# Kernel optimization log

Measured on AMD Instinct MI355X. Metric: run time of the kernel, lower is better.

The kernel has to match this reference:

```python
"""Hybrid bidirectional encoder trunk (Hymba-style parallel head groups), DEPTH post-norm DeepNorm layers.

Each layer:
  p = x @ w_in   (single combined projection, columns = [rg_x 512 | rg_gate 512 | q 512 | k 128 | v 128])
  RG-LRU group : centred width-4 depthwise conv -> bidirectional RG-LRU (separate gates/decay per direction, summed) * gelu(rg_gate)
  attention group: banded windowed GQA (|i-j| <= 128), T5 relative bias (shared table), per-head sink logit
  mix = [rms(rg_out)*g_rg | rms(attn_out)*g_attn] @ w_out
  x = LayerNorm(alpha*x + mix)
  x = LayerNorm(alpha*x + ConvFFN(x)),  ConvFFN = W_down(gelu(dwconv3(x W_g)) * (x W_u))
Inputs : x_prompt (BATCH, SEQ, D_MODEL), x_sample (DEC_BATCH, DEC_SEQ, D_MODEL), stacked per-layer weights.
Outputs: (y_prompt (BATCH, SEQ, D_MODEL), y_sample (DEC_BATCH, DEC_SEQ, D_MODEL)).
"""
import math
import jax, jax.numpy as jnp
from jax import lax
import numpy as np

D_MODEL = 1024
BATCH = 16
SEQ = 2048
DEPTH = 4
DEC_BATCH = 2
DEC_SEQ = 16384

RG_WIDTH = 512
RG_BLOCKS = 8
RG_BLOCK = RG_WIDTH // RG_BLOCKS
RG_CONV = 4
RG_CONV_LEFT = 2
RG_C = 8.0
N_HEADS = 8
N_KV_HEADS = 2
HEAD_DIM = 64
Q_GROUP = N_HEADS // N_KV_HEADS
ATTN_WIDTH = N_HEADS * HEAD_DIM
KV_WIDTH = N_KV_HEADS * HEAD_DIM
WINDOW = 128
BLOCK = 128
N_BUCKETS = 32
MAX_DISTANCE = 128
D_FF = 2816
FFN_CONV = 3
FFN_CONV_LEFT = 1
MIX_WIDTH = RG_WIDTH + ATTN_WIDTH
IN_COLS = 2 * RG_WIDTH + ATTN_WIDTH + 2 * KV_WIDTH
SPLITS = (RG_WIDTH, 2 * RG_WIDTH, 2 * RG_WIDTH + ATTN_WIDTH, 2 * RG_WIDTH + ATTN_WIDTH + KV_WIDTH)
ALPHA = (2 * DEPTH) ** 0.25
BETA = (8 * DEPTH) ** -0.25
LN_EPS = 1e-5
RMS_EPS = 1e-6
NEG = -1e30


def layer_norm(x, g, b):
    xf = x.astype(jnp.float32)
    mu = jnp.mean(xf, axis=-1, keepdims=True)
    var = jnp.mean(jnp.square(xf - mu), axis=-1, keepdims=True)
    y = (xf - mu) * lax.rsqrt(var + LN_EPS) * g.astype(jnp.float32) + b.astype(jnp.float32)
    return y.astype(x.dtype)


def rms_norm(x, g):
    xf = x.astype(jnp.float32)
    y = xf * lax.rsqrt(jnp.mean(xf * xf, axis=-1, keepdims=True) + RMS_EPS) * g.astype(jnp.float32)
    return y.astype(x.dtype)


def depthwise_conv(x, w, b, left):
    k_width = w.shape[0]
    s = x.shape[1]
    xp = jnp.pad(x, ((0, 0), (left, k_width - 1 - left), (0, 0)))
    y = b
    for k in range(k_width):
        y = y + xp[:, k:k + s] * w[k]
    return y


def _combine(left, right):
    a_l, b_l = left
    a_r, b_r = right
    return a_l * a_r, a_r * b_l + b_r


def linear_scan(a, b, reverse):
    _, h = lax.associative_scan(_combine, (a, b), reverse=reverse, axis=1)
    return h


def rglru_bidir(xr, wa, ba, wx, bx, lam):
    bsz, s, _ = xr.shape
    xb = xr.reshape(bsz, s, RG_BLOCKS, RG_BLOCK)
    ga = jnp.einsum('bsnc,enco->ebsno', xb, wa).reshape(2, bsz, s, RG_WIDTH) + ba[:, None, None, :]
    gx = jnp.einsum('bsnc,enco->ebsno', xb, wx).reshape(2, bsz, s, RG_WIDTH) + bx[:, None, None, :]
    r = jax.nn.sigmoid(ga.astype(jnp.float32))
    i = jax.nn.sigmoid(gx.astype(jnp.float32))
    log_a = -RG_C * r * jax.nn.softplus(-lam.astype(jnp.float32))[:, None, None, :]
    a = jnp.exp(log_a)
    bterm = jnp.sqrt(-jnp.expm1(2.0 * log_a)) * (i * xr.astype(jnp.float32)[None])
    h_fwd = linear_scan(a[0], bterm[0], reverse=False)
    h_bwd = linear_scan(a[1], bterm[1], reverse=True)
    return h_fwd + h_bwd


def _band_structure():
    i = np.arange(BLOCK)[:, None]
    c = np.arange(3 * BLOCK)[None, :]
    rel = (c - BLOCK) - i
    half = N_BUCKETS // 2
    exact = half // 2
    n = np.abs(rel)
    large = exact + (np.log(np.maximum(n, 1) / exact) / np.log(MAX_DISTANCE / exact) * (half - exact)).astype(np.int32)
    large = np.minimum(large, half - 1)
    bucket = np.where(n < exact, n, large) + (rel > 0).astype(np.int32) * half
    return bucket.astype(np.int32), n <= WINDOW


def windowed_attention(q, k, v, sink, band_bias, band_mask):
    bsz, s = q.shape[0], q.shape[1]
    nb = s // BLOCK
    qb = q.reshape(bsz, nb, BLOCK, N_KV_HEADS, Q_GROUP, HEAD_DIM)

    def windows(t):
        tp = jnp.pad(t, ((0, 0), (BLOCK, BLOCK), (0, 0), (0, 0)))
        tp = tp.reshape(bsz, nb + 2, BLOCK, N_KV_HEADS, HEAD_DIM)
        return jnp.concatenate([tp[:, :-2], tp[:, 1:-1], tp[:, 2:]], axis=2)

    kw = windows(k)
    vw = windows(v)
    scale = 1.0 / math.sqrt(HEAD_DIM)
    sc = jnp.einsum('bnqhgd,bnkhd->bnhgqk', qb, kw).astype(jnp.float32) * scale
    sc = sc + band_bias.astype(jnp.float32).reshape(N_KV_HEADS, Q_GROUP, BLOCK, 3 * BLOCK)
    key_pos = np.arange(nb)[:, None] * BLOCK + np.arange(3 * BLOCK)[None, :] - BLOCK
    valid = ((key_pos >= 0) & (key_pos < s))[:, None, :] & band_mask[None]
    sc = jnp.where(valid[None, :, None, None], sc, NEG)
    sink_f = sink.astype(jnp.float32).reshape(N_KV_HEADS, Q_GROUP)[:, :, None, None]
    m = jnp.maximum(jnp.max(sc, axis=-1, keepdims=True), sink_f)
    p = jnp.exp(sc - m)
    denom = jnp.sum(p, axis=-1, keepdims=True) + jnp.exp(sink_f - m)
    p = (p / denom).astype(vw.dtype)
    o = jnp.einsum('bnhgqk,bnkhd->bnqhgd', p, vw)
    return o.reshape(bsz, s, ATTN_WIDTH).astype(q.dtype)


def hybrid_mixer(x, w_in, rg_conv_w, rg_conv_b, rg_wa, rg_ba, rg_wx, rg_bx, rg_lambda,
                 attn_sink, band_bias, band_mask, norm_rg_g, norm_attn_g, w_out):
    bsz, s, _ = x.shape
    proj = x @ w_in
    xr, yr, q, k, v = jnp.split(proj, SPLITS, axis=-1)
    xr = depthwise_conv(xr, rg_conv_w, rg_conv_b, RG_CONV_LEFT)
    h = rglru_bidir(xr, rg_wa, rg_ba, rg_wx, rg_bx, rg_lambda)
    rg_out = (h * jax.nn.gelu(yr.astype(jnp.float32))).astype(x.dtype)
    attn_out = windowed_attention(q.reshape(bsz, s, N_HEADS, HEAD_DIM),
                                  k.reshape(bsz, s, N_KV_HEADS, HEAD_DIM),
                                  v.reshape(bsz, s, N_KV_HEADS, HEAD_DIM),
                                  attn_sink, band_bias, band_mask)
    mix = jnp.concatenate([rms_norm(rg_out, norm_rg_g), rms_norm(attn_out, norm_attn_g)], axis=-1)
    return mix @ w_out


def conv_ffn(x, ffn_w_in, ffn_conv_w, ffn_conv_b, ffn_w_out):
    g, u = jnp.split(x @ ffn_w_in, 2, axis=-1)
    g = depthwise_conv(g, ffn_conv_w, ffn_conv_b, FFN_CONV_LEFT)
    return (jax.nn.gelu(g) * u) @ ffn_w_out


def run_trunk(x, w_in, rg_conv_w, rg_conv_b, rg_wa, rg_ba, rg_wx, rg_bx, rg_lambda,
              attn_sink, rel_bias, norm_rg_g, norm_attn_g, w_out, ln1_g, ln1_b,
              ffn_w_in, ffn_conv_w, ffn_conv_b, ffn_w_out, ln2_g, ln2_b):
    buckets, band_mask = _band_structure()
    band_bias = jnp.transpose(rel_bias[buckets], (2, 0, 1))
    for l in range(DEPTH):
        mix = hybrid_mixer(x, w_in[l], rg_conv_w[l], rg_conv_b[l], rg_wa[l], rg_ba[l], rg_wx[l], rg_bx[l],
                           rg_lambda[l], attn_sink[l], band_bias, band_mask, norm_rg_g[l], norm_attn_g[l], w_out[l])
        x = layer_norm(ALPHA * x + mix, ln1_g[l], ln1_b[l])
        f = conv_ffn(x, ffn_w_in[l], ffn_conv_w[l], ffn_conv_b[l], ffn_w_out[l])
        x = layer_norm(ALPHA * x + f, ln2_g[l], ln2_b[l])
    return x


def setup_inputs(seed: int = 0) -> dict:
    key = jax.random.key(seed)
    ks = jax.random.split(key, 24)
    f32 = jnp.float32
    nrm = lambda k, shape, s: jax.random.normal(k, shape, f32) * s
    x_prompt = jax.random.normal(ks[0], (BATCH, SEQ, D_MODEL), f32)
    x_sample = jax.random.normal(ks[1], (DEC_BATCH, DEC_SEQ, D_MODEL), f32)
    w_in = nrm(ks[2], (DEPTH, D_MODEL, IN_COLS), D_MODEL ** -0.5)
    w_in = w_in.at[..., SPLITS[3]:].multiply(BETA)
    rg_conv_w = nrm(ks[3], (DEPTH, RG_CONV, RG_WIDTH), RG_CONV ** -0.5)
    rg_conv_b = nrm(ks[4], (DEPTH, RG_WIDTH), 0.01)
    rg_wa = nrm(ks[5], (DEPTH, 2, RG_BLOCKS, RG_BLOCK, RG_BLOCK), RG_BLOCK ** -0.5)
    rg_ba = nrm(ks[6], (DEPTH, 2, RG_WIDTH), 0.01)
    rg_wx = nrm(ks[7], (DEPTH, 2, RG_BLOCKS, RG_BLOCK, RG_BLOCK), RG_BLOCK ** -0.5)
    rg_bx = nrm(ks[8], (DEPTH, 2, RG_WIDTH), 0.01)
    a_c = jax.random.uniform(ks[9], (DEPTH, 2, RG_WIDTH), f32, minval=0.9, maxval=0.999)
    a0 = a_c ** (1.0 / RG_C)
    rg_lambda = jnp.log(a0) - jnp.log1p(-a0)
    attn_sink = nrm(ks[10], (DEPTH, N_HEADS), 0.5)
    rel_bias = nrm(ks[11], (N_BUCKETS, N_HEADS), 0.2)
    norm_rg_g = 1.0 + nrm(ks[12], (DEPTH, RG_WIDTH), 0.02)
    norm_attn_g = 1.0 + nrm(ks[13], (DEPTH, ATTN_WIDTH), 0.02)
    w_out = nrm(ks[14], (DEPTH, MIX_WIDTH, D_MODEL), BETA * MIX_WIDTH ** -0.5)
    ln1_g = 1.0 + nrm(ks[15], (DEPTH, D_MODEL), 0.02)
    ln1_b = nrm(ks[16], (DEPTH, D_MODEL), 0.02)
    ffn_w_in = nrm(ks[17], (DEPTH, D_MODEL, 2 * D_FF), BETA * D_MODEL ** -0.5)
    ffn_conv_w = nrm(ks[18], (DEPTH, FFN_CONV, D_FF), FFN_CONV ** -0.5)
    ffn_conv_b = nrm(ks[19], (DEPTH, D_FF), 0.01)
    ffn_w_out = nrm(ks[20], (DEPTH, D_FF, D_MODEL), BETA * D_FF ** -0.5)
    ln2_g = 1.0 + nrm(ks[21], (DEPTH, D_MODEL), 0.02)
    ln2_b = nrm(ks[22], (DEPTH, D_MODEL), 0.02)
    return {'x_prompt': x_prompt, 'x_sample': x_sample, 'w_in': w_in, 'rg_conv_w': rg_conv_w,
            'rg_conv_b': rg_conv_b, 'rg_wa': rg_wa, 'rg_ba': rg_ba, 'rg_wx': rg_wx, 'rg_bx': rg_bx,
            'rg_lambda': rg_lambda, 'attn_sink': attn_sink, 'rel_bias': rel_bias, 'norm_rg_g': norm_rg_g,
            'norm_attn_g': norm_attn_g, 'w_out': w_out, 'ln1_g': ln1_g, 'ln1_b': ln1_b,
            'ffn_w_in': ffn_w_in, 'ffn_conv_w': ffn_conv_w, 'ffn_conv_b': ffn_conv_b,
            'ffn_w_out': ffn_w_out, 'ln2_g': ln2_g, 'ln2_b': ln2_b}


def reference(x_prompt, x_sample, w_in, rg_conv_w, rg_conv_b, rg_wa, rg_ba, rg_wx, rg_bx, rg_lambda,
              attn_sink, rel_bias, norm_rg_g, norm_attn_g, w_out, ln1_g, ln1_b,
              ffn_w_in, ffn_conv_w, ffn_conv_b, ffn_w_out, ln2_g, ln2_b):
    y_prompt = run_trunk(x_prompt, w_in, rg_conv_w, rg_conv_b, rg_wa, rg_ba, rg_wx, rg_bx, rg_lambda,
                         attn_sink, rel_bias, norm_rg_g, norm_attn_g, w_out, ln1_g, ln1_b,
                         ffn_w_in, ffn_conv_w, ffn_conv_b, ffn_w_out, ln2_g, ln2_b)
    y_sample = run_trunk(x_sample, w_in, rg_conv_w, rg_conv_b, rg_wa, rg_ba, rg_wx, rg_bx, rg_lambda,
                         attn_sink, rel_bias, norm_rg_g, norm_attn_g, w_out, ln1_g, ln1_b,
                         ffn_w_in, ffn_conv_w, ffn_conv_b, ffn_w_out, ln2_g, ln2_b)
    return (y_prompt, y_sample)
```

## Files before the change

kernel.hip:

```cpp
#include <hip/hip_runtime.h>
#include <hip/hip_cooperative_groups.h>
#include <cstdio>
#include <cstdint>
namespace cg = cooperative_groups;
namespace pg8 {
#define PG8_LAS __attribute__((address_space(3)))
typedef unsigned short bf16_t;
typedef short bf16x8 __attribute__((ext_vector_type(8)));
typedef float f32x4 __attribute__((ext_vector_type(4)));
typedef unsigned u32x4 __attribute__((ext_vector_type(4)));
constexpr int BM = 256, BK = 64, HALF = 128, HTB = HALF * BK * 2  , STAGE_BYTES = 8 * HTB, NXCD = 8, WGM = 8;

__host__ __device__ __forceinline__ int lds_byte(int r, int c) { const int st = (r >> 4) * 2 + (c >> 5), rr = r & 15, cc = c & 31, ob = rr * 64 + cc * 2; return st * 1024 + (ob ^ (((ob >> 9) & 1) << 5)); }
__host__ __device__ __forceinline__ void stage_rc(int b, int& R, int& C) { const int st = b / 1024, sb = b % 1024, swz = sb ^ (((sb >> 9) & 1) << 5); R = (st >> 1) * 16 + swz / 64; C = (st & 1) * 32 + (swz % 64) / 2; }
__host__ __device__ __forceinline__ int perm32(int rho) { const int n = rho >> 4, i = rho & 15; return 8 * (i >> 2) + 4 * n + (i & 3); }

struct Unit { int pm, pn; };
struct Gemm { const bf16_t* A; const bf16_t* Bt; int M, N, K, lda; };

struct StaticOrder {
    int nM, nN, nwg, G, c;
    __host__ __device__ void init(int M, int N, int G_, int c_) { nM = M / BM; nN = N / BM; nwg = nM * nN; G = G_; c = c_; }
    __host__ __device__ bool next(int i, Unit& u) const {
        const long L = (long)i * G + c; if (L >= nwg) return false;
        int wgid = (int)L; { const int q = nwg / NXCD, r = nwg % NXCD, xcd = wgid % NXCD, off = wgid / NXCD; wgid = (xcd < r ? xcd * (q + 1) : r * (q + 1) + (xcd - r) * q) + off; }
        const int nig = WGM * nN, gid = wgid / nig, fm = gid * WGM, gsz = (nM - fm) < WGM ? (nM - fm) : WGM;
        u.pm = fm + ((wgid % nig) % gsz); u.pn = (wgid % nig) / gsz; return true;
    }
    __device__ __forceinline__ void a_ready(const Unit&) const {}
    __device__ __forceinline__ void done(const Unit&) const {}
};

__device__ __forceinline__ unsigned cvt_pk_bf16(float lo, float hi) { unsigned r; asm volatile("v_cvt_pk_bf16_f32 %0, %1, %2" : "=v"(r) : "v"(lo), "v"(hi)); return r; }
typedef float f32x2 __attribute__((ext_vector_type(2)));
__device__ __forceinline__ f32x2 gelu_pk(f32x2 v) {
    const f32x2 av = __builtin_elementwise_abs(v), d = av * 0.2316418882f + 1.0f;
    f32x2 t; t.x = __builtin_amdgcn_rcpf(d.x); t.y = __builtin_amdgcn_rcpf(d.y);
    f32x2 q = t * 0.5307027145f + (-0.7265760135f); q = q * t + 0.7107068705f; q = q * t + (-0.142248368f); q = q * t + 0.127414796f; q = q * t;
    const f32x2 s = (v * v) * (-0.72134752044f);
    f32x2 e; e.x = __builtin_amdgcn_exp2f(s.x); e.y = __builtin_amdgcn_exp2f(s.y);
    const f32x2 m = v * (q * e), r = v - m;
    f32x2 o; o.x = v.x < 0.f ? m.x : r.x; o.y = v.y < 0.f ? m.y : r.y; return o;
}

template <int ACT  > struct EpiBf16 {
    static constexpr bool PERM = true, AFTER_DRAIN = false; static_assert(ACT == 0 || ACT == 1, "EpiBf16: ACT is 0 (none) or 1 (gelu_pk)");
    bf16_t* O; int ldc; const float* bias; int split_cols; size_t split_stride; float scale0;
    __device__ __forceinline__ void operator()(const f32x4 (&acc)[2][2][4][2], const Unit& u, int wr, int wc, int fr, int fq) const {
        const int row0 = u.pm * BM + wr * 64 + fr; int colt = u.pn * BM; bf16_t* base = O;
        float sc = 1.f; if (split_cols) { const int t = colt / split_cols; base += (size_t)t * split_stride; colt -= t * split_cols; if (t == 0) sc = scale0; }
        const int col0 = colt + wc * 32 + 8 * fq, bcol0 = u.pn * BM + wc * 32 + 8 * fq;
        f32x4 bv[2][2];
#pragma unroll
        for (int bj = 0; bj < 2; ++bj)
#pragma unroll
            for (int n = 0; n < 2; ++n) bv[bj][n] = bias ? *(const f32x4*)(bias + bcol0 + bj * HALF + 4 * n) : (f32x4){0.f, 0.f, 0.f, 0.f};
#pragma unroll
        for (int ai = 0; ai < 2; ++ai)
#pragma unroll
            for (int m = 0; m < 4; ++m) { bf16_t* rowp = base + (size_t)(row0 + ai * HALF + m * 16) * ldc + col0;
#pragma unroll
                for (int bj = 0; bj < 2; ++bj) { f32x4 v0 = acc[ai][bj][m][0] + bv[bj][0], v1 = acc[ai][bj][m][1] + bv[bj][1];
                    if (ACT == 1) { f32x2 a = gelu_pk((f32x2){v0[0], v0[1]}), b = gelu_pk((f32x2){v0[2], v0[3]}), c = gelu_pk((f32x2){v1[0], v1[1]}), d = gelu_pk((f32x2){v1[2], v1[3]});
                        v0 = (f32x4){a.x, a.y, b.x, b.y}; v1 = (f32x4){c.x, c.y, d.x, d.y}; }
                    v0 = v0 * sc; v1 = v1 * sc; u32x4 w; w.x = cvt_pk_bf16(v0[0], v0[1]); w.y = cvt_pk_bf16(v0[2], v0[3]); w.z = cvt_pk_bf16(v1[0], v1[1]); w.w = cvt_pk_bf16(v1[2], v1[3]);
                    *(u32x4*)(rowp + bj * HALF) = w; } }
    }
};
template <class Epi, class Sched, bool ALIGN_EPI = false, bool SP2 = false>
__device__ __forceinline__ void gemm_phase(PG8_LAS unsigned char* lds, const Gemm g, const Sched& S, const Epi& E) {
    int tid_ = threadIdx.x; asm volatile("" : "+v"(tid_)); const int tid = tid_, wid = __builtin_amdgcn_readfirstlane(tid >> 6), lane = tid & 63, wr = wid >> 2, wc = wid & 3, fr = lane & 15, fq = lane >> 4;
    const int K = g.K, nt = K / BK;
    unsigned voffA[2], voffB[2];
#pragma unroll
    for (int i = 0; i < 2; ++i) { int R, C; stage_rc(tid * 16 + i * 8192, R, C); const int Rb = Epi::PERM ? ((R & ~31) + perm32(R & 31)) : R;
        voffA[i] = (unsigned)(R * g.lda + C) * 2u; voffB[i] = (unsigned)(Rb * K + C) * 2u; }
    const size_t kstep = (size_t)(BK * 2);
    const size_t hstep = (size_t)HALF * K * 2;
    const size_t tstep = 2 * hstep; const size_t hstepA = (size_t)HALF * g.lda * 2, tstepA = 2 * hstepA;
    const unsigned ldsw = (unsigned)wid * 1024u;
    const int aoff = lds_byte(wr * 64 + fr, fq * 8), boff = lds_byte(wc * 32 + fr, fq * 8);
#define PG8_SA(b, h) (((b) * 2 + (h)) * HTB)
#define PG8_SB(b, h) ((4 + (b) * 2 + (h)) * HTB)
#define PG8_STAGE(bufoff, gbase, voff) do { _Pragma("unroll") for (int _i = 0; _i < 2; ++_i) \
        __builtin_amdgcn_global_load_lds((const unsigned*)((const char*)(gbase) + (voff)[_i]), (PG8_LAS unsigned*)(lds + (bufoff) + ldsw + _i * 8192), 16, 0, 0); } while (0)
#define PG8_LDA(dst, b, h) do { _Pragma("unroll") for (int m = 0; m < 4; ++m) _Pragma("unroll") for (int k = 0; k < 2; ++k) dst[m][k] = *(const PG8_LAS bf16x8*)(lds + PG8_SA(b, h) + aoff + m * 2048 + k * 1024); } while (0)
#define PG8_LDB(dst, b, h) do { _Pragma("unroll") for (int n = 0; n < 2; ++n) _Pragma("unroll") for (int k = 0; k < 2; ++k) dst[n][k] = *(const PG8_LAS bf16x8*)(lds + PG8_SB(b, h) + boff + n * 2048 + k * 1024); } while (0)
#define PG8_MMA(ai, bj, At, Bt) do { __builtin_amdgcn_s_setprio(1); _Pragma("unroll") for (int m = 0; m < 4; ++m) _Pragma("unroll") for (int n = 0; n < 2; ++n) _Pragma("unroll") for (int k = 0; k < 2; ++k) \
        acc[ai][bj][m][n] = __builtin_amdgcn_mfma_f32_16x16x32_bf16(Bt[n][k], At[m][k], acc[ai][bj][m][n], 0, 0, 0); __builtin_amdgcn_s_setprio(0); } while (0)
#define PG8_WAIT_V(n) asm volatile("s_waitcnt vmcnt(" #n ")" ::: "memory")
#define PG8_WAIT_L(n) asm volatile("s_waitcnt lgkmcnt(" #n ")" ::: "memory")
#define PG8_BAR __builtin_amdgcn_s_barrier()
#define PG8_SCHED __builtin_amdgcn_sched_barrier(0)
    Unit cur, nxt; int ui = 0;
    if (!S.next(0, cur)) return;
    f32x4 acc[2][2][4][2];
#pragma unroll
    for (int a = 0; a < 2; ++a)
#pragma unroll
        for (int b = 0; b < 2; ++b)
#pragma unroll
            for (int m = 0; m < 4; ++m)
#pragma unroll
                for (int n = 0; n < 2; ++n) acc[a][b][m][n] = (f32x4){0.f, 0.f, 0.f, 0.f};
    bf16x8 At[4][2], B0[2][2], B1[2][2];
    const char* cA = (const char*)g.A + (size_t)cur.pm * tstepA; const char* cB = (const char*)g.Bt + (size_t)cur.pn * tstep;
    S.a_ready(cur);
    if constexpr (SP2) {
        PG8_STAGE(PG8_SB(0, 0), cB, voffB); PG8_STAGE(PG8_SB(0, 1), cB + hstep, voffB); PG8_STAGE(PG8_SA(0, 0), cA, voffA); PG8_STAGE(PG8_SA(0, 1), cA + hstepA, voffA);
        if (wr == 1) PG8_BAR;
        PG8_WAIT_V(2); PG8_BAR;
        PG8_STAGE(PG8_SB(1, 0), cB + kstep, voffB); PG8_STAGE(PG8_SA(1, 0), cA + kstep, voffA); PG8_STAGE(PG8_SB(1, 1), cB + hstep + kstep, voffB);
        PG8_WAIT_V(6); PG8_BAR;
    } else {
        PG8_STAGE(PG8_SB(0, 0), cB, voffB); PG8_STAGE(PG8_SA(0, 0), cA, voffA); PG8_STAGE(PG8_SB(0, 1), cB + hstep, voffB); PG8_STAGE(PG8_SA(0, 1), cA + hstepA, voffA);
        if (wr == 1) PG8_BAR;
        PG8_WAIT_V(4); PG8_BAR;
        PG8_STAGE(PG8_SB(1, 0), cB + kstep, voffB); PG8_STAGE(PG8_SA(1, 0), cA + kstep, voffA); PG8_STAGE(PG8_SB(1, 1), cB + hstep + kstep, voffB);
        PG8_WAIT_V(6); PG8_BAR;
    }
    for (;;) {
        const bool has_next = S.next(ui + 1, nxt);
        const char* nA = has_next ? (const char*)g.A + (size_t)nxt.pm * tstepA : cA; const char* nB = has_next ? (const char*)g.Bt + (size_t)nxt.pn * tstep : cB;
        for (int t = 0; t < nt; t += 2) {
            const bool last = (t == nt - 2);
            const char* a1 = cA + (size_t)(t + 1) * kstep;
            const char* a2 = last ? nA : cA + (size_t)(t + 2) * kstep; const char* b2 = last ? nB : cB + (size_t)(t + 2) * kstep;
            const char* a3 = a2 + kstep; const char* b3 = b2 + kstep;
            if (last && has_next) S.a_ready(nxt);
            if constexpr (SP2) {
            PG8_LDB(B0, 0, 0); PG8_LDB(B1, 0, 1); PG8_SCHED; PG8_LDA(At, 0, 0); PG8_STAGE(PG8_SA(1, 1), a1 + hstepA, voffA);
            PG8_WAIT_V(8); PG8_WAIT_L(0); PG8_BAR; PG8_MMA(0, 0, At, B0); PG8_MMA(0, 1, At, B1); PG8_BAR; PG8_SCHED;
            PG8_LDA(At, 0, 1); PG8_STAGE(PG8_SB(0, 0), b2, voffB); PG8_STAGE(PG8_SB(0, 1), b2 + hstep, voffB); PG8_STAGE(PG8_SA(0, 0), a2, voffA);
            PG8_WAIT_V(8); PG8_WAIT_L(0); PG8_BAR; PG8_MMA(1, 0, At, B0); PG8_MMA(1, 1, At, B1); PG8_BAR; PG8_SCHED;
            PG8_LDB(B0, 1, 0); PG8_LDB(B1, 1, 1); PG8_SCHED; PG8_LDA(At, 1, 0); PG8_STAGE(PG8_SA(0, 1), a2 + hstepA, voffA);
            PG8_WAIT_V(8); PG8_WAIT_L(0); PG8_BAR; PG8_MMA(0, 0, At, B0); PG8_MMA(0, 1, At, B1); PG8_BAR; PG8_SCHED;
            PG8_LDA(At, 1, 1); PG8_STAGE(PG8_SB(1, 0), b3, voffB); PG8_STAGE(PG8_SB(1, 1), b3 + hstep, voffB); PG8_STAGE(PG8_SA(1, 0), a3, voffA);
            PG8_WAIT_V(8); PG8_WAIT_L(0); PG8_BAR; PG8_MMA(1, 0, At, B0); PG8_MMA(1, 1, At, B1); PG8_BAR; PG8_SCHED;
            } else {
            PG8_LDB(B0, 0, 0); PG8_SCHED; PG8_LDA(At, 0, 0); PG8_STAGE(PG8_SA(1, 1), a1 + hstepA, voffA);
            PG8_WAIT_L(8); PG8_BAR; PG8_WAIT_L(0); PG8_MMA(0, 0, At, B0); PG8_BAR; PG8_SCHED;
            PG8_LDB(B1, 0, 1); PG8_STAGE(PG8_SB(0, 0), b2, voffB);
            PG8_BAR; PG8_WAIT_L(0); PG8_MMA(0, 1, At, B1); PG8_BAR;
            PG8_LDA(At, 0, 1); PG8_STAGE(PG8_SA(0, 0), a2, voffA);
            PG8_BAR; PG8_WAIT_L(0); PG8_MMA(1, 0, At, B0); PG8_BAR; PG8_SCHED;
            PG8_STAGE(PG8_SB(0, 1), b2 + hstep, voffB);
            PG8_WAIT_V(6); PG8_BAR; PG8_MMA(1, 1, At, B1); PG8_BAR;
            PG8_LDB(B0, 1, 0); PG8_SCHED; PG8_LDA(At, 1, 0); PG8_STAGE(PG8_SA(0, 1), a2 + hstepA, voffA);
            PG8_WAIT_L(8); PG8_BAR; PG8_WAIT_L(0); PG8_MMA(0, 0, At, B0); PG8_BAR; PG8_SCHED;
            PG8_LDB(B1, 1, 1); PG8_STAGE(PG8_SB(1, 0), b3, voffB);
            PG8_BAR; PG8_WAIT_L(0); PG8_MMA(0, 1, At, B1); PG8_BAR;
            PG8_LDA(At, 1, 1); PG8_STAGE(PG8_SA(1, 0), a3, voffA);
            PG8_BAR; PG8_WAIT_L(0); PG8_MMA(1, 0, At, B0); PG8_BAR; PG8_SCHED;
            PG8_STAGE(PG8_SB(1, 1), b3 + hstep, voffB);
            PG8_WAIT_V(6); PG8_BAR; PG8_MMA(1, 1, At, B1); PG8_BAR;
            }
        }
        if constexpr (ALIGN_EPI) { if (wr == 0) PG8_BAR; }
        if constexpr (!Epi::AFTER_DRAIN) { E(acc, cur, wr, wc, fr, fq); S.done(cur); }
        if (!has_next) break;
#pragma unroll
        for (int a = 0; a < 2; ++a)
// ... 21 lines not shown
#undef PG8_BAR
#undef PG8_SCHED
}
}
#define LAS __attribute__((address_space(3)))
typedef unsigned short bf16;
typedef short bf16x8 __attribute__((ext_vector_type(8)));
typedef float f32x4 __attribute__((ext_vector_type(4)));
typedef unsigned v4u __attribute__((ext_vector_type(4)));
typedef unsigned v2u __attribute__((ext_vector_type(2)));

constexpr int NTOK = 65536, NPROMPT = 32768, DM = 1024, NPROJ = 1792, DFF = 2816, NGU = 5632, DEPTH = 4;
constexpr float ALPHA = 1.681792830507429f;
constexpr size_t MiB = 1u << 20;
constexpr size_t WS_C8 = 1 * MiB;
constexpr size_t WS_W = 2 * MiB;
constexpr size_t W_IN_E = (size_t)NPROJ * DM, W_OUT_E = (size_t)DM * DM, W_FI_E = (size_t)NGU * DM, W_FO_E = (size_t)DM * DFF, W_G_E = 2 * 2 * 8 * 64 * 64;
constexpr size_t W_LAYER_E = W_IN_E + W_OUT_E + W_FI_E + W_FO_E + W_G_E;
constexpr size_t WS_AGG = 92 * MiB;
constexpr size_t WS_CARRY = 100 * MiB;
constexpr size_t WS_XB = 128 * MiB;
constexpr size_t WS_PROJ = 256 * MiB;
constexpr size_t WS_GU = 256 * MiB;
constexpr size_t WS_H = 608 * MiB;
static_assert(WS_W + W_LAYER_E * 2 * DEPTH <= WS_AGG, "weights fit");
static_assert(WS_PROJ + (size_t)NTOK * NPROJ * 2 <= WS_H && WS_GU + (size_t)(NTOK / 2) * NGU * 2 <= WS_H && WS_H + (size_t)NTOK * DFF * 2 <= 1024 * MiB, "ws map");
constexpr int LDS_BYTES = 147456;

struct Params {
  const float* in[23];
  float* out;
  unsigned char* ws;
};

__device__ __forceinline__ unsigned f2bf(float f) { unsigned u = __builtin_bit_cast(unsigned, f); return (u + 0x7fffu + ((u >> 16) & 1u)) >> 16; }
__device__ __forceinline__ unsigned pk2(float lo, float hi) { return pg8::cvt_pk_bf16(lo, hi); }
__device__ __forceinline__ float bf2f(unsigned v) { return __builtin_bit_cast(float, v << 16); }
__device__ __forceinline__ float bflo(unsigned w) { return __builtin_bit_cast(float, w << 16); }
__device__ __forceinline__ float bfhi(unsigned w) { return __builtin_bit_cast(float, w & 0xffff0000u); }
__device__ __forceinline__ float fast_sigmoid(float x) { return __builtin_amdgcn_rcpf(1.0f + __builtin_amdgcn_exp2f(-1.4426950408889634f * x)); }
__device__ __forceinline__ float gelu_tanh(float x) { const float u = x * (1.5957691216057308f + 0.0713548162726f * x * x); return x * fast_sigmoid(u); }
__device__ __forceinline__ void seq_bounds(int t, int& s0, int& s1) { if (t < NPROMPT) { s0 = t & ~2047; s1 = s0 + 2048; } else { s0 = NPROMPT + ((t - NPROMPT) & ~16383); s1 = s0 + 16384; } }
__device__ __forceinline__ float wave_sum(float v) {
#pragma unroll
  for (int o = 1; o < 64; o <<= 1) v += __shfl_xor(v, o);
  return v;
}

namespace pg8 {
struct EpiProj {
  static constexpr bool PERM = true, AFTER_DRAIN = false;
  bf16_t* O; int ldc; int g_lo, g_hi;
  __device__ __forceinline__ void operator()(const f32x4 (&acc)[2][2][4][2], const Unit& u, int wr, int wc, int fr, int fq) const {
    const int row0 = u.pm * BM + wr * 64 + fr; const int col0 = u.pn * BM + wc * 32 + 8 * fq;
    const bool act = (u.pn >= g_lo && u.pn < g_hi);
#pragma unroll
    for (int ai = 0; ai < 2; ++ai)
#pragma unroll
      for (int m = 0; m < 4; ++m) { bf16_t* rowp = O + (size_t)(row0 + ai * HALF + m * 16) * ldc + col0;
#pragma unroll
        for (int bj = 0; bj < 2; ++bj) { f32x4 v0 = acc[ai][bj][m][0], v1 = acc[ai][bj][m][1];
          if (act) {
#pragma unroll
            for (int e = 0; e < 4; ++e) { v0[e] = gelu_tanh(v0[e]); v1[e] = gelu_tanh(v1[e]); } }
          u32x4 w; w.x = cvt_pk_bf16(v0[0], v0[1]); w.y = cvt_pk_bf16(v0[2], v0[3]); w.z = cvt_pk_bf16(v1[0], v1[1]); w.w = cvt_pk_bf16(v1[2], v1[3]);
          *(u32x4*)(rowp + bj * HALF) = w; } }
  }
};
struct EpiRes {
  static constexpr bool PERM = false, AFTER_DRAIN = false;
  const float* base0; const float* base1; float* out; float alpha;
  __device__ __forceinline__ void operator()(const f32x4 (&acc)[2][2][4][2], const Unit& u, int wr, int wc, int fr, int fq) const {
    const int col0 = u.pn * BM + wc * 32 + 4 * fq;
#pragma unroll
    for (int ai = 0; ai < 2; ++ai)
#pragma unroll
      for (int m = 0; m < 4; ++m) { const int row = u.pm * BM + ai * HALF + wr * 64 + m * 16 + fr; const float* b = row < NPROMPT ? base0 : base1; const size_t off = (size_t)row * DM + col0;
#pragma unroll
        for (int bj = 0; bj < 2; ++bj)
#pragma unroll
          for (int n = 0; n < 2; ++n) { const f32x4 bs = *(const f32x4*)(b + off + bj * HALF + n * 16); *(f32x4*)(out + off + bj * HALF + n * 16) = bs * alpha + acc[ai][bj][m][n]; } }
  }
};
}

__device__ __forceinline__ void p0_transpose_item(const float* W, int K, int N, bf16* WT, float* scr, int item, int lane) {
  const int nblk = N / 32, kb = item / nblk, nb = item % nblk, k0 = 64 * kb, n0 = 32 * nb;
#pragma unroll 8
  for (int i = 0; i < 32; ++i) { const int kk = 2 * i + (lane >> 5); scr[kk * 33 + (lane & 31)] = W[(size_t)(k0 + kk) * N + n0 + (lane & 31)]; }
  asm volatile("s_waitcnt vmcnt(0) lgkmcnt(0)" ::: "memory");
  const int c = lane & 7;
#pragma unroll
  for (int j = 0; j < 4; ++j) { const int n = (lane >> 3) + 8 * j; const float* s = scr + (8 * c) * 33 + n;
    v4u o; o.x = pk2(s[0 * 33], s[1 * 33]); o.y = pk2(s[2 * 33], s[3 * 33]); o.z = pk2(s[4 * 33], s[5 * 33]); o.w = pk2(s[6 * 33], s[7 * 33]);
    *(v4u*)(WT + (size_t)(n0 + n) * K + k0 + 8 * c) = o; }
  asm volatile("s_waitcnt lgkmcnt(0)" ::: "memory");
}

__device__ __forceinline__ void p0_prologue(const Params& p, unsigned char* lds, int gw, int NGW, int lane, int wave) {
  float* scr = (float*)(lds + wave * 16384);
  bf16* Wb = (bf16*)(p.ws + WS_W);
  constexpr int I_IN = (DM / 64) * (NPROJ / 32), I_OUT = (DM / 64) * (DM / 32), I_FI = (DM / 64) * (NGU / 32), I_FO = (DFF / 64) * (DM / 32), I_G = 64;
  constexpr int I_LAYER = I_IN + I_OUT + I_FI + I_FO + I_G;
  for (int it = gw; it < I_LAYER * DEPTH; it += NGW) {
    const int l = it / I_LAYER; int r = it % I_LAYER;
    bf16* wl = Wb + (size_t)l * W_LAYER_E;
    if (r < I_IN) { p0_transpose_item(p.in[2] + (size_t)l * DM * NPROJ, DM, NPROJ, wl, scr, r, lane); continue; } r -= I_IN;
    if (r < I_OUT) { p0_transpose_item(p.in[14] + (size_t)l * DM * DM, DM, DM, wl + W_IN_E, scr, r, lane); continue; } r -= I_OUT;
    if (r < I_FI) { p0_transpose_item(p.in[17] + (size_t)l * DM * NGU, DM, NGU, wl + W_IN_E + W_OUT_E, scr, r, lane); continue; } r -= I_FI;
    if (r < I_FO) { p0_transpose_item(p.in[20] + (size_t)l * DFF * DM, DFF, DM, wl + W_IN_E + W_OUT_E + W_FI_E, scr, r, lane); continue; } r -= I_FO;
    {
      const int ty = r >> 5, e = (r >> 4) & 1, n = (r >> 1) & 7, item = r & 1;
      const float* src = (ty == 0 ? p.in[5] : p.in[7]) + (size_t)((l * 2 + e) * 8 + n) * 4096;
      bf16* dst = wl + W_IN_E + W_OUT_E + W_FI_E + W_FO_E + (size_t)(((e * 2 + ty) * 8) + n) * 4096;
      p0_transpose_item(src, 64, 64, dst, scr, item, lane);
    }
  }
  bf16* XB = (bf16*)(p.ws + WS_XB);
  for (int m = gw; m < NTOK; m += NGW) {
    const float* src = (m < NPROMPT) ? p.in[0] + (size_t)m * DM : p.in[1] + (size_t)(m - NPROMPT) * DM;
    const f32x4* xr = (const f32x4*)src + lane;
    v2u* o = (v2u*)(XB + (size_t)m * DM) + lane;
#pragma unroll
    for (int j = 0; j < 4; ++j) { const f32x4 v = xr[64 * j]; v2u w; w.x = pk2(v.x, v.y); w.y = pk2(v.z, v.w); o[64 * j] = w; }
  }
  float* c8 = (float*)(p.ws + WS_C8);
  for (int i = gw * 64 + lane; i < DEPTH * 2 * 512; i += NGW * 64) c8[i] = 8.0f * log1pf(expf(-p.in[9][i]));
}

__device__ __forceinline__ void ln_rows(float* X, bf16* XB, const float* gam, const float* bet, int gw, int NGW, int lane) {
  f32x4 gv[4], bv[4];
#pragma unroll
  for (int j = 0; j < 4; ++j) { gv[j] = ((const f32x4*)gam)[lane + 64 * j]; bv[j] = ((const f32x4*)bet)[lane + 64 * j]; }
  for (int m = gw; m < NTOK; m += NGW) {
    f32x4* xr = (f32x4*)(X + (size_t)m * DM) + lane;
    f32x4 v[4]; float s = 0.f;
#pragma unroll
    for (int j = 0; j < 4; ++j) { v[j] = xr[64 * j]; s += (v[j].x + v[j].y) + (v[j].z + v[j].w); }
    const float mean = wave_sum(s) * (1.f / DM); float s2 = 0.f;
#pragma unroll
    for (int j = 0; j < 4; ++j) { v[j] = v[j] - mean; s2 += (v[j].x * v[j].x + v[j].y * v[j].y) + (v[j].z * v[j].z + v[j].w * v[j].w); }
    const float rstd = 1.f / sqrtf(wave_sum(s2) * (1.f / DM) + 1e-5f);
    v2u* o8 = (v2u*)(XB + (size_t)m * DM) + lane;
#pragma unroll
    for (int j = 0; j < 4; ++j) { const f32x4 y = v[j] * rstd * gv[j] + bv[j]; xr[64 * j] = y; v2u w; w.x = pk2(y.x, y.y); w.y = pk2(y.z, y.w); o8[64 * j] = w; }
  }
}

constexpr int XCS = 520;
template <bool FINAL, int E>
__device__ __forceinline__ void rg_dir(const Params& p, const bf16* XC, int l, int chunk, int wave, int fr, int g, int nb, f32x4 (&hs)[4]) {
  const bf16* gT = (const bf16*)(p.ws + WS_W) + (size_t)l * W_LAYER_E + W_IN_E + W_OUT_E + W_FI_E + W_FO_E;
  const float* c8t = (const float*)(p.ws + WS_C8);
  {
    const int ch = 64 * wave + 16 * nb + fr;
    f32x4 ga[4], gx[4];
#pragma unroll
    for (int mb = 0; mb < 4; ++mb) { ga[mb] = (f32x4){0.f, 0.f, 0.f, 0.f}; gx[mb] = (f32x4){0.f, 0.f, 0.f, 0.f}; }
    const bf16* wa = gT + ((size_t)((E * 2 + 0) * 8 + wave) * 64 + 16 * nb + fr) * 64 + 8 * g;
    const bf16* wx = wa + 8 * 4096;
#pragma unroll
    for (int ks = 0; ks < 2; ++ks) {
      const bf16x8 Ba = *(const bf16x8*)(wa + 32 * ks), Bx = *(const bf16x8*)(wx + 32 * ks);
#pragma unroll
      for (int mb = 0; mb < 4; ++mb) {
        const bf16x8 A = *(const bf16x8*)(XC + (16 * mb + fr) * XCS + 64 * wave + 32 * ks + 8 * g);
        ga[mb] = __builtin_amdgcn_mfma_f32_16x16x32_bf16(A, Ba, ga[mb], 0, 0, 0);
        gx[mb] = __builtin_amdgcn_mfma_f32_16x16x32_bf16(A, Bx, gx[mb], 0, 0, 0);
      }
    }
    const float ba = p.in[6][(l * 2 + E) * 512 + ch], bx = p.in[8][(l * 2 + E) * 512 + ch], c8 = c8t[(l * 2 + E) * 512 + ch];
#pragma unroll
    for (int mb = 0; mb < 4; ++mb)
#pragma unroll
      for (int j = 0; j < 4; ++j) {
        const float r = fast_sigmoid(ga[mb][j] + ba), ii = fast_sigmoid(gx[mb][j] + bx);
        const float la = -c8 * r;
        const float a = __builtin_amdgcn_exp2f(1.4426950408889634f * la);
        const float y = 2.0f * la;
        const float poly = -y * (1.0f + y * (0.5f + y * (0.16666667f + y * (0.041666668f + y * (0.008333334f + y * 0.0013888889f)))));
        const float om = (y > -0.3f) ? poly : (1.0f - a * a);
        const float xcv = bf2f(XC[(16 * mb + 4 * g + j) * XCS + ch]);
        ga[mb][j] = a; gx[mb][j] = __builtin_amdgcn_sqrtf(om) * ii * xcv;
      }
    float Hc = 0.f, Ac = 1.f;
    if (FINAL) Hc = ((const float*)(p.ws + WS_CARRY))[((size_t)chunk * 2 + E) * 512 + ch];
#pragma unroll
    for (int mbi = 0; mbi < 4; ++mbi) {
      const int mb = (E == 0) ? mbi : 3 - mbi;
      float P = 1.f, Hl = 0.f, hl[4], pl[4];
#pragma unroll
      for (int ji = 0; ji < 4; ++ji) { const int j = (E == 0) ? ji : 3 - ji; Hl = ga[mb][j] * Hl + gx[mb][j]; P *= ga[mb][j]; hl[j] = Hl; pl[j] = P; }
// ... 176 lines not shown
      { v4u t; t.x = pk2(S[0][0], S[0][1]); t.y = pk2(S[0][2], S[0][3]); t.z = pk2(S[1][0], S[1][1]); t.w = pk2(S[1][2], S[1][3]);
        const bf16x8 P = __builtin_bit_cast(bf16x8, t);
#pragma unroll
        for (int db = 0; db < 4; ++db) O[qb][db] = __builtin_amdgcn_mfma_f32_16x16x32_bf16(Vf[db], P, O[qb][db], 0, 0, 0); }
    }
    }
  }
#pragma unroll
  for (int qb = 0; qb < 4; ++qb) { float L = lsum[qb]; L += __shfl_xor(L, 16); L += __shfl_xor(L, 32); const float inv = 1.0f / L; float s = 0.f;
#pragma unroll
    for (int db = 0; db < 4; ++db) { O[qb][db] = O[qb][db] * inv; s += (O[qb][db][0] * O[qb][db][0] + O[qb][db][1] * O[qb][db][1]) + (O[qb][db][2] * O[qb][db][2] + O[qb][db][3] * O[qb][db][3]); }
    s += __shfl_xor(s, 16); s += __shfl_xor(s, 32);
    if (g == 0) SSQ[(16 * qb + fr) * 8 + wave] = s; }
  __syncthreads();
  if (tid < 64) { float s = 0.f;
#pragma unroll
    for (int w8 = 0; w8 < 8; ++w8) s += SSQ[tid * 8 + w8];
    RSTD[tid] = 1.0f / sqrtf(s * (1.0f / 512.0f) + 1e-6f); }
  __syncthreads();
#pragma unroll
  for (int qb = 0; qb < 4; ++qb) { const float r = RSTD[16 * qb + fr];
#pragma unroll
    for (int db = 0; db < 4; ++db) { const int ch = 64 * h + 16 * db + 4 * g; const f32x4 gv = *(const f32x4*)(p.in[13] + (size_t)l * 512 + ch);
      const f32x4 o = O[qb][db] * r * gv; v2u w; w.x = pk2(o[0], o[1]); w.y = pk2(o[2], o[3]);
      *(v2u*)(proj + (size_t)(q0 + 16 * qb + fr) * NPROJ + 1024 + ch) = w; } }
}

__device__ __forceinline__ void attn_bias_table(const Params& p, unsigned char* lds, int tid) {
  float* BIAS = (float*)(lds + 36864);
  for (int idx = tid; idx < 8 * 257; idx += 512) { const int hh = idx / 257, r = idx % 257 - 128; const int n = r < 0 ? -r : r; int b;
    if (n < 8) b = n; else { const int k = 31 - __clz((n * n) >> 6); b = 8 + k; if (b > 15) b = 15; }
    if (r > 0) b += 16;
    BIAS[hh * 260 + r + 128] = p.in[11][b * 8 + hh]; }
}

__device__ __forceinline__ void ffn_gate_rows(const Params& p, int l, int r0, int nrows, int gtid, int nthreads) {
  const bf16* gu = (const bf16*)(p.ws + WS_GU); bf16* H = (bf16*)(p.ws + WS_H);
  const float* cw = p.in[18] + (size_t)l * 3 * DFF; const float* cb = p.in[19] + (size_t)l * DFF;
  const int total = nrows * (DFF / 8);
  for (int idx = gtid; idx < total; idx += nthreads) {
    const int rr = idx / (DFF / 8), c0 = (idx % (DFF / 8)) * 8, row = r0 + rr;
    int s0, s1; seq_bounds(row, s0, s1);
    const bf16* gp = gu + (size_t)rr * NGU + c0;
    const v4u gm = *(const v4u*)gp, uu = *(const v4u*)(gp + DFF);
    v4u gl = (v4u){0u, 0u, 0u, 0u}, gr = (v4u){0u, 0u, 0u, 0u};
    if (row > s0) gl = *(const v4u*)(gp - NGU);
    if (row + 1 < s1) gr = *(const v4u*)(gp + NGU);
    float o[8];
    const unsigned gmw[4] = {gm.x, gm.y, gm.z, gm.w}, glw[4] = {gl.x, gl.y, gl.z, gl.w}, grw[4] = {gr.x, gr.y, gr.z, gr.w}, uw[4] = {uu.x, uu.y, uu.z, uu.w};
#pragma unroll
    for (int q = 0; q < 4; ++q) {
#pragma unroll
      for (int hlf = 0; hlf < 2; ++hlf) { const int c = c0 + 2 * q + hlf;
        const float a = hlf ? bfhi(glw[q]) : bflo(glw[q]), b = hlf ? bfhi(gmw[q]) : bflo(gmw[q]), d = hlf ? bfhi(grw[q]) : bflo(grw[q]), uv = hlf ? bfhi(uw[q]) : bflo(uw[q]);
        const float cv = cb[c] + cw[c] * a + cw[DFF + c] * b + cw[2 * DFF + c] * d;
        o[2 * q + hlf] = gelu_tanh(cv) * uv; } }
    v4u w; w.x = pk2(o[0], o[1]); w.y = pk2(o[2], o[3]); w.z = pk2(o[4], o[5]); w.w = pk2(o[6], o[7]);
    *(v4u*)(H + (size_t)row * DFF + c0) = w;
  }
}

__global__ void __launch_bounds__(512, 2) fwd_kernel(Params p) {
  cg::grid_group grid = cg::this_grid();
  extern __shared__ __attribute__((aligned(16))) unsigned char lds[];
  const int G = gridDim.x, bx = blockIdx.x, NGW = G * 8;
#define TIDS int tid = threadIdx.x; asm volatile("" : "+v"(tid)); const int lane = tid & 63, wave = __builtin_amdgcn_readfirstlane(tid >> 6), gw = bx * 8 + wave; (void)lane; (void)gw;
  float* X = p.out;
  bf16* XB = (bf16*)(p.ws + WS_XB);
  bf16* proj = (bf16*)(p.ws + WS_PROJ);
  bf16* GU = (bf16*)(p.ws + WS_GU);
  bf16* H = (bf16*)(p.ws + WS_H);
  PG8_LAS unsigned char* glds = (PG8_LAS unsigned char*)lds;

#ifndef ONLY
#define ONLY 0
#endif
#define PH(k) if (ONLY == 0 || ONLY == (k))
  PH(1) { TIDS p0_prologue(p, lds, gw, NGW, lane, wave); }
  grid.sync();

  for (int l = 0; l < DEPTH; ++l) {
    const bf16* wl = (const bf16*)(p.ws + WS_W) + (size_t)l * W_LAYER_E;
    const bf16* w_in_t = wl; const bf16* w_out_t = wl + W_IN_E; const bf16* w_fi_t = w_out_t + W_OUT_E; const bf16* w_fo_t = w_fi_t + W_FI_E;
    PH(2) { pg8::Gemm g{XB, w_in_t, NTOK, NPROJ, DM, DM}; pg8::StaticOrder S; S.init(NTOK, NPROJ, G, bx);
      pg8::EpiProj E{proj, NPROJ, 2, 4};
      pg8::gemm_phase<pg8::EpiProj, pg8::StaticOrder, true, true>(glds, g, S, E); }
    grid.sync();
    PH(3) { TIDS for (int u = bx; u < 1024; u += G) rg_unit<false>(p, lds, l, u, tid, lane, wave); }
    PH(4) { TIDS attn_bias_table(p, lds, tid);
    __syncthreads();
    for (int u = bx; u < 1024; u += G) attn_unit(p, lds, l, u, tid, lane, wave); }
    grid.sync();
    PH(5) { TIDS rg_carry(p, gw, NGW, lane); }
    grid.sync();
    PH(6) { TIDS for (int u = bx; u < 1024; u += G) rg_unit<true>(p, lds, l, u, tid, lane, wave); }
    grid.sync();
    PH(7) { pg8::Gemm g{proj + 512, w_out_t, NTOK, DM, DM, NPROJ}; pg8::StaticOrder S; S.init(NTOK, DM, G, bx);
      pg8::EpiRes E{l == 0 ? p.in[0] : X, l == 0 ? p.in[1] - (size_t)NPROMPT * DM : X, X, ALPHA};
      pg8::gemm_phase<pg8::EpiRes, pg8::StaticOrder, true, true>(glds, g, S, E); }
    grid.sync();
    PH(8) { TIDS ln_rows(X, XB, p.in[15] + (size_t)l * DM, p.in[16] + (size_t)l * DM, gw, NGW, lane); }
    grid.sync();
    for (int hf = 0; hf < 2; ++hf) {
      PH(9) { pg8::Gemm g{XB + (size_t)hf * (NTOK / 2) * DM, w_fi_t, NTOK / 2, NGU, DM, DM}; pg8::StaticOrder S; S.init(NTOK / 2, NGU, G, bx);
        pg8::EpiProj E{GU, NGU, 0, 0};
        pg8::gemm_phase<pg8::EpiProj, pg8::StaticOrder, true, true>(glds, g, S, E); }
      grid.sync();
      PH(10) { TIDS ffn_gate_rows(p, l, hf * (NTOK / 2), NTOK / 2, bx * 512 + tid, G * 512); }
      grid.sync();
    }
    PH(11) { pg8::Gemm g{H, w_fo_t, NTOK, DM, DFF, DFF}; pg8::StaticOrder S; S.init(NTOK, DM, G, bx);
      pg8::EpiRes E{X, X, X, ALPHA};
      pg8::gemm_phase<pg8::EpiRes, pg8::StaticOrder, true, true>(glds, g, S, E); }
    grid.sync();
    PH(12) { TIDS ln_rows(X, XB, p.in[21] + (size_t)l * DM, p.in[22] + (size_t)l * DM, gw, NGW, lane); }
    grid.sync();
  }
}

extern "C" void kernel_launch(void* const* d_in, const int* in_sizes, int n_in, void* d_out, int out_size, void* d_ws, size_t ws_size, hipStream_t stream) {
  static int grid_blocks = 0;
  if (!grid_blocks) {
    int dev = 0, cus = 0, per_cu = 0;
    (void)hipGetDevice(&dev);
    (void)hipDeviceGetAttribute(&cus, hipDeviceAttributeMultiprocessorCount, dev);
    (void)hipFuncSetAttribute((const void*)fwd_kernel, hipFuncAttributeMaxDynamicSharedMemorySize, LDS_BYTES);
    (void)hipOccupancyMaxActiveBlocksPerMultiprocessor(&per_cu, fwd_kernel, 512, LDS_BYTES);
    if (per_cu < 1) per_cu = 1;
    grid_blocks = cus * per_cu;
    if (grid_blocks > 256) grid_blocks = 256;
  }
  Params p{};
  for (int i = 0; i < 23; ++i) p.in[i] = (const float*)d_in[i];
  p.out = (float*)d_out; p.ws = (unsigned char*)d_ws;
  void* args[] = {&p};
  hipError_t e = hipLaunchCooperativeKernel((void*)fwd_kernel, dim3(grid_blocks), dim3(512), args, LDS_BYTES, stream);
  if (e != hipSuccess) fprintf(stderr, "cooperative launch failed: %s (grid %d)\n", hipGetErrorString(e), grid_blocks);
}
```

Measured before the change: 12.06 ms.

## Fuse FFN depthwise conv and gating into up-projection GEMM epilogue

The FFN gate/up GEMM now computes overlapping 256-row tiles with a stride of 254 rows. Its epilogue applies the width-3 depthwise conv, using DPP lane rotations and an LDS exchange for neighbouring rows, then applies gelu and the gate multiply and writes H directly. The W_gate/W_up columns are interleaved during weight transposition so each tile holds matching gate and up columns. This removes the GU intermediate round trip, the separate gate pass and two grid syncs per layer. The cost is about 1% redundant GEMM rows, a heavier epilogue with extra barriers, and edge handling at the halo rows.

```diff
diff --git a/kernel.hip b/kernel.hip
--- a/kernel.hip
+++ b/kernel.hip
@@ -16,7 +16,7 @@
 __host__ __device__ __forceinline__ int perm32(int rho) { const int n = rho >> 4, i = rho & 15; return 8 * (i >> 2) + 4 * n + (i & 3); }
 
 struct Unit { int pm, pn; };
-struct Gemm { const bf16_t* A; const bf16_t* Bt; int M, N, K, lda; };
+struct Gemm { const bf16_t* A; const bf16_t* Bt; int M, N, K, lda, a_tile_rows; };
 
 struct StaticOrder {
     int nM, nN, nwg, G, c;
@@ -77,7 +77,7 @@
         voffA[i] = (unsigned)(R * g.lda + C) * 2u; voffB[i] = (unsigned)(Rb * K + C) * 2u; }
     const size_t kstep = (size_t)(BK * 2);
     const size_t hstep = (size_t)HALF * K * 2;
-    const size_t tstep = 2 * hstep; const size_t hstepA = (size_t)HALF * g.lda * 2, tstepA = 2 * hstepA;
+    const size_t tstep = 2 * hstep; const size_t hstepA = (size_t)HALF * g.lda * 2, tstepA = (size_t)g.a_tile_rows * g.lda * 2;
     const unsigned ldsw = (unsigned)wid * 1024u;
     const int aoff = lds_byte(wr * 64 + fr, fq * 8), boff = lds_byte(wc * 32 + fr, fq * 8);
 #define PG8_SA(b, h) (((b) * 2 + (h)) * HTB)
@@ -265,10 +265,61 @@
           for (int n = 0; n < 2; ++n) { const f32x4 bs = *(const f32x4*)(b + off + bj * HALF + n * 16); *(f32x4*)(out + off + bj * HALF + n * 16) = bs * alpha + acc[ai][bj][m][n]; } }
   }
 };
-}
-
+__device__ __forceinline__ float dpp_ror1(float x) { return __builtin_bit_cast(float, __builtin_amdgcn_update_dpp(0, __builtin_bit_cast(int, x), 0x121, 0xf, 0xf, false)); }
+__device__ __forceinline__ float dpp_rol1(float x) { return __builtin_bit_cast(float, __builtin_amdgcn_update_dpp(0, __builtin_bit_cast(int, x), 0x12F, 0xf, 0xf, false)); }
+struct EpiFfn {
+  static constexpr bool PERM = true, AFTER_DRAIN = false;
+  bf16_t* Hout; const float* cw; const float* cb; PG8_LAS float* xch;
+  __device__ __forceinline__ void operator()(const f32x4 (&acc)[2][2][4][2], const Unit& u, int wr, int wc, int fr, int fq) const {
+    const int chl = wc * 32 + 8 * fq, c0 = u.pn * 128 + chl;
+#pragma unroll
+    for (int ai = 0; ai < 2; ++ai) { const int sl = 2 * ai + wr;
+      if (fr == 0) { *(PG8_LAS f32x4*)(xch + (sl * 2 + 0) * 128 + chl) = acc[ai][0][0][0]; *(PG8_LAS f32x4*)(xch + (sl * 2 + 0) * 128 + chl + 4) = acc[ai][0][0][1]; }
+      if (fr == 15) { *(PG8_LAS f32x4*)(xch + (sl * 2 + 1) * 128 + chl) = acc[ai][0][3][0]; *(PG8_LAS f32x4*)(xch + (sl * 2 + 1) * 128 + chl + 4) = acc[ai][0][3][1]; } }
+    f32x4 w0[2], w1[2], w2[2], bb[2];
+#pragma unroll
+    for (int n = 0; n < 2; ++n) { w0[n] = *(const f32x4*)(cw + c0 + 4 * n); w1[n] = *(const f32x4*)(cw + DFF + c0 + 4 * n); w2[n] = *(const f32x4*)(cw + 2 * DFF + c0 + 4 * n); bb[n] = *(const f32x4*)(cb + c0 + 4 * n); }
+    asm volatile("s_waitcnt lgkmcnt(0)" ::: "memory"); __builtin_amdgcn_s_barrier(); asm volatile("" ::: "memory");
+    const int tok0 = 254 * u.pm - 1;
+#pragma unroll
+    for (int ai = 0; ai < 2; ++ai) { const int sl = 2 * ai + wr;
+#pragma unroll
+      for (int m = 0; m < 4; ++m) {
+        const int rho = ai * HALF + wr * 64 + m * 16 + fr, tok = tok0 + rho;
+        int s0, s1; seq_bounds(tok, s0, s1);
+        const bool is_start = (tok == s0), is_end = (tok == s1 - 1);
+        u32x4 w;
+#pragma unroll
+        for (int n = 0; n < 2; ++n) {
+          const f32x4 gm = acc[ai][0][m][n]; f32x4 gl, gr;
+          f32x4 el, er;
+          if (m == 0) { const int sp = sl > 0 ? sl - 1 : 0; el = *(const PG8_LAS f32x4*)(xch + (sp * 2 + 1) * 128 + chl + 4 * n); }
+          if (m == 3) { const int sn = sl < 3 ? sl + 1 : 3; er = *(const PG8_LAS f32x4*)(xch + (sn * 2 + 0) * 128 + chl + 4 * n); }
+#pragma unroll
+          for (int e = 0; e < 4; ++e) {
+            const float a = dpp_ror1(gm[e]), b = dpp_rol1(gm[e]);
+            float al, bl;
+            if (m == 0) al = el[e]; else al = dpp_ror1(acc[ai][0][m > 0 ? m - 1 : 0][n][e]);
+            if (m == 3) bl = er[e]; else bl = dpp_rol1(acc[ai][0][m < 3 ? m + 1 : 3][n][e]);
+            gl[e] = (fr == 0) ? al : a; gr[e] = (fr == 15) ? bl : b;
+            if (is_start) gl[e] = 0.f;
+            if (is_end) gr[e] = 0.f;
+          }
+          const f32x4 gc = bb[n] + w0[n] * gl + w1[n] * gm + w2[n] * gr; const f32x4 uu = acc[ai][1][m][n];
+          const float h0 = gelu_tanh(gc[0]) * uu[0], h1 = gelu_tanh(gc[1]) * uu[1], h2 = gelu_tanh(gc[2]) * uu[2], h3 = gelu_tanh(gc[3]) * uu[3];
+          if (n == 0) { w.x = cvt_pk_bf16(h0, h1); w.y = cvt_pk_bf16(h2, h3); } else { w.z = cvt_pk_bf16(h0, h1); w.w = cvt_pk_bf16(h2, h3); }
+        }
+        if (rho >= 1 && rho <= 254 && tok < NTOK) *(u32x4*)(Hout + (size_t)tok * DFF + c0) = w;
+      } }
+    asm volatile("s_waitcnt lgkmcnt(0)" ::: "memory"); __builtin_amdgcn_s_barrier(); asm volatile("" ::: "memory");
+  }
+};
+}
+
+template <bool FFNPERM = false>
 __device__ __forceinline__ void p0_transpose_item(const float* W, int K, int N, bf16* WT, float* scr, int item, int lane) {
   const int nblk = N / 32, kb = item / nblk, nb = item % nblk, k0 = 64 * kb, n0 = 32 * nb;
+  int d0 = n0; if (FFNPERM) { const int c = n0 < DFF ? n0 : n0 - DFF; d0 = 256 * (c >> 7) + (n0 < DFF ? 0 : 128) + (c & 127); }
 #pragma unroll 8
   for (int i = 0; i < 32; ++i) { const int kk = 2 * i + (lane >> 5); scr[kk * 33 + (lane & 31)] = W[(size_t)(k0 + kk) * N + n0 + (lane & 31)]; }
   asm volatile("s_waitcnt vmcnt(0) lgkmcnt(0)" ::: "memory");
@@ -276,7 +327,7 @@
 #pragma unroll
   for (int j = 0; j < 4; ++j) { const int n = (lane >> 3) + 8 * j; const float* s = scr + (8 * c) * 33 + n;
     v4u o; o.x = pk2(s[0 * 33], s[1 * 33]); o.y = pk2(s[2 * 33], s[3 * 33]); o.z = pk2(s[4 * 33], s[5 * 33]); o.w = pk2(s[6 * 33], s[7 * 33]);
-    *(v4u*)(WT + (size_t)(n0 + n) * K + k0 + 8 * c) = o; }
+    *(v4u*)(WT + (size_t)(d0 + n) * K + k0 + 8 * c) = o; }
   asm volatile("s_waitcnt lgkmcnt(0)" ::: "memory");
 }
 
@@ -290,7 +341,7 @@
     bf16* wl = Wb + (size_t)l * W_LAYER_E;
     if (r < I_IN) { p0_transpose_item(p.in[2] + (size_t)l * DM * NPROJ, DM, NPROJ, wl, scr, r, lane); continue; } r -= I_IN;
     if (r < I_OUT) { p0_transpose_item(p.in[14] + (size_t)l * DM * DM, DM, DM, wl + W_IN_E, scr, r, lane); continue; } r -= I_OUT;
-    if (r < I_FI) { p0_transpose_item(p.in[17] + (size_t)l * DM * NGU, DM, NGU, wl + W_IN_E + W_OUT_E, scr, r, lane); continue; } r -= I_FI;
+    if (r < I_FI) { p0_transpose_item<true>(p.in[17] + (size_t)l * DM * NGU, DM, NGU, wl + W_IN_E + W_OUT_E, scr, r, lane); continue; } r -= I_FI;
     if (r < I_FO) { p0_transpose_item(p.in[20] + (size_t)l * DFF * DM, DFF, DM, wl + W_IN_E + W_OUT_E + W_FI_E, scr, r, lane); continue; } r -= I_FO;
     {
       const int ty = r >> 5, e = (r >> 4) & 1, n = (r >> 1) & 7, item = r & 1;
@@ -633,7 +684,7 @@
   for (int l = 0; l < DEPTH; ++l) {
     const bf16* wl = (const bf16*)(p.ws + WS_W) + (size_t)l * W_LAYER_E;
     const bf16* w_in_t = wl; const bf16* w_out_t = wl + W_IN_E; const bf16* w_fi_t = w_out_t + W_OUT_E; const bf16* w_fo_t = w_fi_t + W_FI_E;
-    PH(2) { pg8::Gemm g{XB, w_in_t, NTOK, NPROJ, DM, DM}; pg8::StaticOrder S; S.init(NTOK, NPROJ, G, bx);
+    PH(2) { pg8::Gemm g{XB, w_in_t, NTOK, NPROJ, DM, DM, 256}; pg8::StaticOrder S; S.init(NTOK, NPROJ, G, bx);
       pg8::EpiProj E{proj, NPROJ, 2, 4};
       pg8::gemm_phase<pg8::EpiProj, pg8::StaticOrder, true, true>(glds, g, S, E); }
     grid.sync();
@@ -646,21 +697,17 @@
     grid.sync();
     PH(6) { TIDS for (int u = bx; u < 1024; u += G) rg_unit<true>(p, lds, l, u, tid, lane, wave); }
     grid.sync();
-    PH(7) { pg8::Gemm g{proj + 512, w_out_t, NTOK, DM, DM, NPROJ}; pg8::StaticOrder S; S.init(NTOK, DM, G, bx);
+    PH(7) { pg8::Gemm g{proj + 512, w_out_t, NTOK, DM, DM, NPROJ, 256}; pg8::StaticOrder S; S.init(NTOK, DM, G, bx);
       pg8::EpiRes E{l == 0 ? p.in[0] : X, l == 0 ? p.in[1] - (size_t)NPROMPT * DM : X, X, ALPHA};
       pg8::gemm_phase<pg8::EpiRes, pg8::StaticOrder, true, true>(glds, g, S, E); }
     grid.sync();
     PH(8) { TIDS ln_rows(X, XB, p.in[15] + (size_t)l * DM, p.in[16] + (size_t)l * DM, gw, NGW, lane); }
     grid.sync();
-    for (int hf = 0; hf < 2; ++hf) {
-      PH(9) { pg8::Gemm g{XB + (size_t)hf * (NTOK / 2) * DM, w_fi_t, NTOK / 2, NGU, DM, DM}; pg8::StaticOrder S; S.init(NTOK / 2, NGU, G, bx);
-        pg8::EpiProj E{GU, NGU, 0, 0};
-        pg8::gemm_phase<pg8::EpiProj, pg8::StaticOrder, true, true>(glds, g, S, E); }
-      grid.sync();
-      PH(10) { TIDS ffn_gate_rows(p, l, hf * (NTOK / 2), NTOK / 2, bx * 512 + tid, G * 512); }
-      grid.sync();
-    }
-    PH(11) { pg8::Gemm g{H, w_fo_t, NTOK, DM, DFF, DFF}; pg8::StaticOrder S; S.init(NTOK, DM, G, bx);
+    PH(9) { pg8::Gemm g{XB - DM, w_fi_t, NTOK, NGU, DM, DM, 254}; pg8::StaticOrder S; S.init(NTOK, NGU, G, bx); S.nM = 259; S.nwg = 259 * S.nN;
+      pg8::EpiFfn E{H, p.in[18] + (size_t)l * 3 * DFF, p.in[19] + (size_t)l * DFF, (PG8_LAS float*)(glds + 131072)};
+      pg8::gemm_phase<pg8::EpiFfn, pg8::StaticOrder, true, true>(glds, g, S, E); }
+    grid.sync();
+    PH(11) { pg8::Gemm g{H, w_fo_t, NTOK, DM, DFF, DFF, 256}; pg8::StaticOrder S; S.init(NTOK, DM, G, bx);
       pg8::EpiRes E{X, X, X, ALPHA};
       pg8::gemm_phase<pg8::EpiRes, pg8::StaticOrder, true, true>(glds, g, S, E); }
     grid.sync();
```

Result: faster. 10.50 ms (-12.9%).
